# Kernel optimization log

Hardware: AMD Instinct MI355X
Metric: run time of the kernel (lower is better)

## Reference

```python
"""Hybrid streaming-encoder residual block: parallel token mixers with sigmoid-gated merge.

One trunk layer, repeated DEPTH times. All token mixers are chunk-causal (CHUNK = 64).
Each layer:
  adaLN modulation from the per-sequence conditioning vector c gives shift/scale/gate
  for the token-mixing sub-layer and the channel-mixing sub-layer.
  Token-mixing sub-layer on u = x*(1+scale)+shift:
    one combined input projection, columns partitioned into
      mixer A (LFM2-style short gated conv): B, C, h  -> y_A = B * causal_dwconv3(C * h)
      mixer B (DSA sparse attention): q, k, v (GQA, NoPE) + lightning indexer q_idx, k_idx, w_idx;
               each query keeps top-k keys by the indexer score among chunk-causal keys and
               attends over the gathered keys only
      branch gates g_A, g_B (per channel, from u)
    merged = sigmoid(g_A) * (y_A W_A) + sigmoid(g_B) * (y_B W_B); out = merged W_o
    x <- LayerNorm(alpha * x + (1 + gate) * out)             (DeepNorm post-norm)
  Channel-mixing sub-layer (ConvFFN gated MLP):
    [a, b] = u W_up; a = causal_dwconv3(a); y = (gelu(a) * b) W_down
    x <- LayerNorm(alpha * x + (1 + gate) * y)
Inputs: x (BATCH, SEQ, D_MODEL), c (BATCH, D_MODEL), per-layer weights stacked on a leading DEPTH axis.
Output: (BATCH, SEQ, D_MODEL).
"""
import jax, jax.numpy as jnp
from jax import lax
import numpy as np

D_MODEL = 2048
BATCH = 2
SEQ = 4096
DEPTH = 1

CHUNK = 64
CONV_W = 3
D_CONV = D_MODEL
N_HEADS = 16
N_KV_HEADS = 4
HEAD_DIM = 128
GROUP = N_HEADS // N_KV_HEADS
D_ATTN = N_HEADS * HEAD_DIM
D_KV = N_KV_HEADS * HEAD_DIM
IDX_HEADS = 16
IDX_DIM = 64
IDX_W_SCALE = (IDX_HEADS * IDX_DIM) ** -0.5
TOPK_MAX = 256
Q_BLOCK = 128
D_FF = 5632
ALPHA = (2.0 * DEPTH) ** 0.25
BETA = (8.0 * DEPTH) ** -0.25
LN_EPS = 1e-5
N_MOD = 6

_IN_SIZES = (D_CONV, D_CONV, D_CONV,
             D_ATTN, D_KV, D_KV,
             IDX_HEADS * IDX_DIM, IDX_DIM, IDX_HEADS,
             D_MODEL, D_MODEL)
D_IN = sum(_IN_SIZES)


def layer_norm(x, g, b):
    xf = x.astype(jnp.float32)
    mu = jnp.mean(xf, axis=-1, keepdims=True)
    var = jnp.mean(jnp.square(xf - mu), axis=-1, keepdims=True)
    y = (xf - mu) * lax.rsqrt(var + LN_EPS)
    return (y * g.astype(jnp.float32) + b.astype(jnp.float32)).astype(x.dtype)


def causal_dwconv(h, w):
    S = h.shape[1]
    hp = jnp.pad(h, ((0, 0), (CONV_W - 1, 0), (0, 0)))
    out = hp[:, 0:S] * w[0]
    for j in range(1, CONV_W):
        out = out + hp[:, j:j + S] * w[j]
    return out


def dsa_attention(q, k, v, q_idx, k_idx, w_idx):
    B, S = q.shape[0], q.shape[1]
    topk = min(TOPK_MAX, S // 4)
    nblk = S // Q_BLOCK
    key_pos = jnp.arange(S)
    f32 = jnp.float32
    k_idx32 = k_idx.astype(f32)

    def to_blocks(a):
        return jnp.swapaxes(a.reshape((B, nblk, Q_BLOCK) + a.shape[2:]), 0, 1)

    def block_fn(args):
        blk, qb, qib, wb = args
        q_pos = blk * Q_BLOCK + jnp.arange(Q_BLOCK)
        limit = (q_pos // CHUNK + 1) * CHUNK
        admissible = key_pos[None, :] < limit[:, None]
        dots = jnp.einsum('bqhd,bsd->bqhs', qib.astype(f32), k_idx32)
        score = jnp.einsum('bqh,bqhs->bqs', wb.astype(f32), jax.nn.relu(dots))
        score = jnp.where(admissible[None], score, -jnp.inf)
        _, sel = lax.top_k(score, topk)
        valid = sel < limit[None, :, None]
        ks = jax.vmap(lambda kb, ib: kb[ib])(k, sel)
        vs = jax.vmap(lambda vb, ib: vb[ib])(v, sel)
        qg = qb.reshape(B, Q_BLOCK, N_KV_HEADS, GROUP, HEAD_DIM)
        logits = jnp.einsum('bqngd,bqknd->bqngk', qg.astype(f32), ks.astype(f32)) * (HEAD_DIM ** -0.5)
        logits = jnp.where(valid[:, :, None, None, :], logits, -jnp.inf)
        p = jax.nn.softmax(logits, axis=-1)
        o = jnp.einsum('bqngk,bqknd->bqngd', p, vs.astype(f32))
        return o.reshape(B, Q_BLOCK, D_ATTN).astype(q.dtype)

    out = lax.map(block_fn, (jnp.arange(nblk), to_blocks(q), to_blocks(q_idx), to_blocks(w_idx)))
    return jnp.swapaxes(out, 0, 1).reshape(B, S, D_ATTN)


def setup_inputs(seed: int = 0) -> dict:
    key = jax.random.key(seed)
    ks = jax.random.split(key, 20)
    f32 = jnp.float32
    L = DEPTH

    def nrm(k, shape, scale):
        return jax.random.normal(k, shape, f32) * scale

    return {
        "x": nrm(ks[0], (BATCH, SEQ, D_MODEL), 1.0),
        "c": nrm(ks[1], (BATCH, D_MODEL), 1.0),
        "w_cond": nrm(ks[2], (L, D_MODEL, N_MOD * D_MODEL), 0.2 * D_MODEL ** -0.5),
        "b_cond": nrm(ks[3], (L, N_MOD * D_MODEL), 0.01),
        "w_in": nrm(ks[4], (L, D_MODEL, D_IN), D_MODEL ** -0.5),
        "conv_a": nrm(ks[5], (L, CONV_W, D_CONV), CONV_W ** -0.5),
        "idx_kn_g": 1.0 + nrm(ks[6], (L, IDX_DIM), 0.02),
        "idx_kn_b": nrm(ks[7], (L, IDX_DIM), 0.02),
        "w_a": nrm(ks[8], (L, D_CONV, D_MODEL), D_CONV ** -0.5),
        "w_b": nrm(ks[9], (L, D_ATTN, D_MODEL), D_ATTN ** -0.5),
        "w_o": nrm(ks[10], (L, D_MODEL, D_MODEL), BETA * D_MODEL ** -0.5),
        "ln1_g": 1.0 + nrm(ks[11], (L, D_MODEL), 0.02),
        "ln1_b": nrm(ks[12], (L, D_MODEL), 0.02),
        "w_up": nrm(ks[13], (L, D_MODEL, 2 * D_FF), D_MODEL ** -0.5),
        "conv_f": nrm(ks[14], (L, CONV_W, D_FF), CONV_W ** -0.5),
        "w_down": nrm(ks[15], (L, D_FF, D_MODEL), BETA * D_FF ** -0.5),
        "ln2_g": 1.0 + nrm(ks[16], (L, D_MODEL), 0.02),
        "ln2_b": nrm(ks[17], (L, D_MODEL), 0.02),
    }


def reference(x, c, w_cond, b_cond, w_in, conv_a, idx_kn_g, idx_kn_b, w_a, w_b, w_o,
              ln1_g, ln1_b, w_up, conv_f, w_down, ln2_g, ln2_b):
    B, S, D = x.shape
    offsets = [int(o) for o in np.cumsum(_IN_SIZES)[:-1]]
    c_act = jax.nn.silu(c)
    for l in range(DEPTH):
        mod = (jnp.einsum('bd,de->be', c_act, w_cond[l]) + b_cond[l])[:, None, :]
        sh_m, sc_m, g_m, sh_f, sc_f, g_f = jnp.split(mod, N_MOD, axis=-1)

        u = x * (1.0 + sc_m) + sh_m
        proj = jnp.einsum('bsd,de->bse', u, w_in[l])
        cb, cc, ch, q, k, v, qi, ki, wi, ga, gb = jnp.split(proj, offsets, axis=-1)

        y_a = cb * causal_dwconv(cc * ch, conv_a[l])

        ki = layer_norm(ki, idx_kn_g[l], idx_kn_b[l])
        y_b = dsa_attention(q.reshape(B, S, N_HEADS, HEAD_DIM),
                            k.reshape(B, S, N_KV_HEADS, HEAD_DIM),
                            v.reshape(B, S, N_KV_HEADS, HEAD_DIM),
                            qi.reshape(B, S, IDX_HEADS, IDX_DIM),
                            ki,
                            wi * IDX_W_SCALE)

        merged = (jax.nn.sigmoid(ga) * jnp.einsum('bsc,cd->bsd', y_a, w_a[l])
                  + jax.nn.sigmoid(gb) * jnp.einsum('bsc,cd->bsd', y_b, w_b[l]))
        mix_out = jnp.einsum('bsd,de->bse', merged, w_o[l])
        x = layer_norm(ALPHA * x + (1.0 + g_m) * mix_out, ln1_g[l], ln1_b[l])

        u = x * (1.0 + sc_f) + sh_f
        h_act, h_gate = jnp.split(jnp.einsum('bsd,df->bsf', u, w_up[l]), 2, axis=-1)
        h_act = causal_dwconv(h_act, conv_f[l])
        y = jnp.einsum('bsf,fd->bsd', jax.nn.gelu(h_act) * h_gate, w_down[l])
        x = layer_norm(ALPHA * x + (1.0 + g_f) * y, ln2_g[l], ln2_b[l])
    return x
```

## Files before the change

kernel.hip:

```cpp
#include <hip/hip_runtime.h>
#include <hip/hip_cooperative_groups.h>
#include <cstdio>
namespace cg = cooperative_groups;

#define LAS __attribute__((address_space(3)))
typedef unsigned short bf16_t;
typedef short bf16x8 __attribute__((ext_vector_type(8)));
typedef float f32x4 __attribute__((ext_vector_type(4)));
typedef float f32x16 __attribute__((ext_vector_type(16)));
typedef unsigned u32x4 __attribute__((ext_vector_type(4)));
typedef unsigned u32x2 __attribute__((ext_vector_type(2)));

constexpr int NB = 2, SEQ = 4096, DM = 2048, MT = NB * SEQ;
constexpr int NPROJ = 14592;
constexpr int DFF = 5632, NMOD = 12288;
constexpr float ALPHA = 1.189207115002721f;
constexpr float LN_EPS = 1e-5f;
constexpr int NWAVES = 8, NTHR = 512;
constexpr int LDS_BYTES = 147456;

constexpr size_t al256(size_t x) { return (x + 255) & ~(size_t)255; }
constexpr size_t WS_PART = 1u << 20;
constexpr size_t WS_MOD  = WS_PART + al256((size_t)8 * 2 * NMOD * 4);
constexpr size_t WS_WIN  = WS_MOD + al256((size_t)2 * NMOD * 4);
constexpr size_t WS_WA   = WS_WIN + (size_t)NPROJ * DM * 2;
constexpr size_t WS_WB   = WS_WA + (size_t)DM * DM * 2;
constexpr size_t WS_WO   = WS_WB + (size_t)DM * DM * 2;
constexpr size_t WS_WUP  = WS_WO + (size_t)DM * DM * 2;
constexpr size_t WS_WD   = WS_WUP + (size_t)2 * DFF * DM * 2;
constexpr size_t WS_U    = WS_WD + (size_t)DM * DFF * 2;
constexpr size_t ACT     = (size_t)MT * DM * 2;
constexpr size_t WS_CB   = WS_U + ACT;
constexpr size_t WS_CC   = WS_CB + ACT;
constexpr size_t WS_CH   = WS_CC + ACT;
constexpr size_t WS_Q    = WS_CH + ACT;
constexpr size_t WS_GA   = WS_Q + ACT;
constexpr size_t WS_GB   = WS_GA + ACT;
constexpr size_t WS_K    = WS_GB + ACT;
constexpr size_t WS_V    = WS_K + (size_t)MT * 512 * 2;
constexpr size_t WS_VT   = WS_V + (size_t)MT * 512 * 2;
constexpr size_t WS_QI   = WS_VT + (size_t)MT * 512 * 2;
constexpr size_t WS_KW   = WS_QI + (size_t)MT * 1024 * 2;
constexpr size_t WS_KIB  = WS_KW + (size_t)MT * 256 * 2;
constexpr size_t WS_WIF  = WS_KIB + (size_t)MT * 64 * 2;
constexpr size_t WS_MASK = WS_WIF + (size_t)MT * 16 * 4;
constexpr size_t WS_END  = WS_MASK + (size_t)MT * 64 * 8;
constexpr size_t WS_Z    = WS_CC;
constexpr size_t WS_HA   = WS_CB;
constexpr size_t WS_HG   = WS_CB + (size_t)MT * DFF * 2;
constexpr size_t WS_Z2   = WS_CB;
static_assert(WS_HG + (size_t)MT * DFF * 2 <= WS_K, "up-proj overlay fits in the proj region");

__device__ __forceinline__ unsigned cvt_pk_bf16(float lo, float hi) { unsigned r; asm volatile("v_cvt_pk_bf16_f32 %0, %1, %2" : "=v"(r) : "v"(lo), "v"(hi)); return r; }
__device__ __forceinline__ float bflo(unsigned w) { return __uint_as_float(w << 16); }
__device__ __forceinline__ float bfhi(unsigned w) { return __uint_as_float(w & 0xffff0000u); }
__device__ __forceinline__ float sigmoidf_(float g) { return __builtin_amdgcn_rcpf(1.0f + __expf(-g)); }
__device__ __forceinline__ float wave_sum(float v) {
#pragma unroll
    for (int o = 1; o < 64; o <<= 1) v += __shfl_xor(v, o);
    return v;
}

namespace pg8 {
constexpr int BM = 256, BK = 64, HALF = 128, HTB = HALF * BK * 2, STAGE_BYTES = 8 * HTB, NXCD = 8, WGM = 8;
__host__ __device__ __forceinline__ int lds_byte(int r, int c) { const int st = (r >> 4) * 2 + (c >> 5), rr = r & 15, cc = c & 31, ob = rr * 64 + cc * 2; return st * 1024 + (ob ^ (((ob >> 9) & 1) << 5)); }
// ... 140 lines not shown
    __device__ __forceinline__ void operator()(const AccT& acc, const pg8::Unit& u, int wr, int wc, int fr, int fq) const {
        bf16_t* base = (u.pn < 22) ? HA : HG; const int c0 = (u.pn < 22 ? u.pn : u.pn - 22) * 256;
        EPI_LOOP_BEGIN
            u32x4 w; w.x = cvt_pk_bf16(v0[0], v0[1]); w.y = cvt_pk_bf16(v0[2], v0[3]); w.z = cvt_pk_bf16(v1[0], v1[1]); w.w = cvt_pk_bf16(v1[2], v1[3]);
            *(u32x4*)(base + (size_t)row * DFF + c0 + ct) = w;
        EPI_LOOP_END
    }
};
struct EpiGate1 {
    const bf16_t* G; float* TMP;
    __device__ __forceinline__ void operator()(const AccT& acc, const pg8::Unit& u, int wr, int wc, int fr, int fq) const {
        EPI_LOOP_BEGIN
            const size_t off = (size_t)row * DM + u.pn * 256 + ct;
            const u32x4 g = *(const u32x4*)(G + off);
            f32x4 o0, o1;
            o0[0] = sigmoidf_(bflo(g.x)) * v0[0]; o0[1] = sigmoidf_(bfhi(g.x)) * v0[1]; o0[2] = sigmoidf_(bflo(g.y)) * v0[2]; o0[3] = sigmoidf_(bfhi(g.y)) * v0[3];
            o1[0] = sigmoidf_(bflo(g.z)) * v1[0]; o1[1] = sigmoidf_(bfhi(g.z)) * v1[1]; o1[2] = sigmoidf_(bflo(g.w)) * v1[2]; o1[3] = sigmoidf_(bfhi(g.w)) * v1[3];
            *(f32x4*)(TMP + off) = o0; *(f32x4*)(TMP + off + 4) = o1;
        EPI_LOOP_END
    }
};
struct EpiGate2 {
    const bf16_t* G; const float* TMP; bf16_t* OUT;
    __device__ __forceinline__ void operator()(const AccT& acc, const pg8::Unit& u, int wr, int wc, int fr, int fq) const {
        EPI_LOOP_BEGIN
            const size_t off = (size_t)row * DM + u.pn * 256 + ct;
            const u32x4 g = *(const u32x4*)(G + off);
            const f32x4 t0 = *(const f32x4*)(TMP + off), t1 = *(const f32x4*)(TMP + off + 4);
            f32x4 o0, o1;
            o0[0] = t0[0] + sigmoidf_(bflo(g.x)) * v0[0]; o0[1] = t0[1] + sigmoidf_(bfhi(g.x)) * v0[1]; o0[2] = t0[2] + sigmoidf_(bflo(g.y)) * v0[2]; o0[3] = t0[3] + sigmoidf_(bfhi(g.y)) * v0[3];
            o1[0] = t1[0] + sigmoidf_(bflo(g.z)) * v1[0]; o1[1] = t1[1] + sigmoidf_(bfhi(g.z)) * v1[1]; o1[2] = t1[2] + sigmoidf_(bflo(g.w)) * v1[2]; o1[3] = t1[3] + sigmoidf_(bfhi(g.w)) * v1[3];
            u32x4 w; w.x = cvt_pk_bf16(o0[0], o0[1]); w.y = cvt_pk_bf16(o0[2], o0[3]); w.z = cvt_pk_bf16(o1[0], o1[1]); w.w = cvt_pk_bf16(o1[2], o1[3]);
            *(u32x4*)(OUT + off) = w;
        EPI_LOOP_END
    }
};
struct EpiRes {
    const float* X; const float* gmod  ; float* Z;
    __device__ __forceinline__ void operator()(const AccT& acc, const pg8::Unit& u, int wr, int wc, int fr, int fq) const {
        const float* gm = gmod + (u.pm >= 16 ? NMOD : 0) + u.pn * 256;
        EPI_LOOP_BEGIN
            const size_t off = (size_t)row * DM + u.pn * 256 + ct;
            const f32x4 x0 = *(const f32x4*)(X + off), x1 = *(const f32x4*)(X + off + 4);
            const f32x4 g0 = *(const f32x4*)(gm + ct), g1 = *(const f32x4*)(gm + ct + 4);
            f32x4 o0, o1;
#pragma unroll
            for (int j = 0; j < 4; ++j) { o0[j] = ALPHA * x0[j] + (1.0f + g0[j]) * v0[j]; o1[j] = ALPHA * x1[j] + (1.0f + g1[j]) * v1[j]; }
            *(f32x4*)(Z + off) = o0; *(f32x4*)(Z + off + 4) = o1;
        EPI_LOOP_END
    }
};

template <bool WIN>
__device__ __forceinline__ void transpose_item(const float* W, int K, int N, int NP, bf16_t* WT, LAS float* scr, int item, int lane) {
    const int nblk = NP / 32, kb = item / nblk, nb = item % nblk, k0 = 64 * kb, n0 = 32 * nb;
    int np = n0 + (lane & 31), sc = np; bool valid = true;
    if (WIN) {
        if (np < 10240) sc = np;
        else if (np < 12288) sc = 10320 + (np - 10240);
        else if (np < 14336) sc = 12368 + (np - 12288);
        else if (np < 14416) sc = 10240 + (np - 14336);
        else { valid = false; sc = 0; }
    }
#pragma unroll 8
    for (int i = 0; i < 32; ++i) { const int kk = 2 * i + (lane >> 5); scr[kk * 33 + (lane & 31)] = valid ? W[(size_t)(k0 + kk) * N + sc] : 0.0f; }
    asm volatile("s_waitcnt lgkmcnt(0)" ::: "memory");
    const int c = lane & 7;
#pragma unroll
    for (int j = 0; j < 4; ++j) { const int n = (lane >> 3) + 8 * j; const LAS float* s = scr + (8 * c) * 33 + n;
        u32x4 o; o.x = cvt_pk_bf16(s[0 * 33], s[1 * 33]); o.y = cvt_pk_bf16(s[2 * 33], s[3 * 33]); o.z = cvt_pk_bf16(s[4 * 33], s[5 * 33]); o.w = cvt_pk_bf16(s[6 * 33], s[7 * 33]);
        *(u32x4*)(WT + (size_t)(n0 + n) * K + k0 + 8 * c) = o; }
    asm volatile("s_waitcnt lgkmcnt(0)" ::: "memory");
}

#define XB_TMO      128
#define XB_XCNT(j)  (256  + 64 * (j))
#define XB_XSUB(j)  (1280 + 64 * (j))
#define XB_XGEN(j)  (2304 + 64 * (j))
#define XB_TOP      3328
#define XB_TOPGEN   3392
#define XCD_BAR_WORDS 3456
#define XB_SPIN_CAP (1u << 20)
__device__ __forceinline__ unsigned xb_ld(unsigned* p)              { return __hip_atomic_load(p, __ATOMIC_RELAXED, __HIP_MEMORY_SCOPE_AGENT); }
__device__ __forceinline__ unsigned xb_add(unsigned* p, unsigned v) { return __hip_atomic_fetch_add(p, v, __ATOMIC_RELAXED, __HIP_MEMORY_SCOPE_AGENT); }
__device__ __forceinline__ unsigned xb_xcc_id() { return (unsigned)__builtin_amdgcn_s_getreg((3 << 11) | 20) & 0xFu; }
#define XB_SPIN(cond, bar) do { unsigned _sp = 0; while (cond) { __builtin_amdgcn_s_sleep(1); \
    if ((++_sp & 255u) == 0u) { if (xb_ld(&(bar)[XB_TMO])) break; if (_sp > XB_SPIN_CAP) { atomicAdd(&(bar)[XB_TMO], 1u); break; } } } } while (0)
struct XcdBarrier { unsigned* bar; unsigned x; volatile LAS unsigned* st; };
__device__ __forceinline__ XcdBarrier xcd_barrier_post(unsigned* bar, volatile LAS unsigned* st) {
    XcdBarrier b; b.bar = bar; b.x = xb_xcc_id(); b.st = st;
    if (threadIdx.x == 0) (void)xb_add(&bar[XB_XCNT(b.x)], 1u);
    return b;
}
__device__ __forceinline__ void xcd_barrier_complete(unsigned* bar, unsigned x, unsigned& nloc, unsigned& nx) {
    const unsigned G = gridDim.x * gridDim.y * gridDim.z;
    unsigned sum, cnt, mine, sp = 0u;
    for (;;) {
        sum = 0u; cnt = 0u; mine = 0u;
#pragma unroll
        for (unsigned j = 0; j < 16; ++j) { const unsigned c = xb_ld(&bar[XB_XCNT(j)]); sum += c; cnt += (c > 0u) ? 1u : 0u; mine = (j == x) ? c : mine; }
        if (sum == G) break;
        __builtin_amdgcn_s_sleep(1);
        if ((++sp & 255u) == 0u) { if (xb_ld(&bar[XB_TMO])) break; if (sp > XB_SPIN_CAP) { atomicAdd(&bar[XB_TMO], 1u); break; } }
    }
    nloc = mine > 0u ? mine : 1u; nx = cnt > 0u ? cnt : 1u;
}
__device__ __forceinline__ void xcd_barrier(const XcdBarrier& b) {
    asm volatile("s_waitcnt vmcnt(0)" ::: "memory");
    __syncthreads();
    if (threadIdx.x == 0) {
        unsigned* bar = b.bar;
        __builtin_amdgcn_s_waitcnt(0);
        unsigned nloc = b.st[0], nx = b.st[1];
        if (nloc == 0u) { xcd_barrier_complete(bar, b.x, nloc, nx); b.st[0] = nloc; b.st[1] = nx; }
        const unsigned old = xb_add(&bar[XB_XSUB(b.x)], 1u);
        const unsigned gen = old / nloc;
        if (old + 1u == (gen + 1u) * nloc) {
            __builtin_amdgcn_fence(__ATOMIC_RELEASE, "agent");
            asm volatile("s_waitcnt vmcnt(0)" ::: "memory");
            const unsigned og = xb_add(&bar[XB_TOP], 1u);
            const unsigned tg = og / nx;
            if (og + 1u == (tg + 1u) * nx) xb_add(&bar[XB_TOPGEN], 1u);
            else XB_SPIN(xb_ld(&bar[XB_TOPGEN]) == tg, bar);
            __builtin_amdgcn_fence(__ATOMIC_ACQUIRE, "agent");
            xb_add(&bar[XB_XGEN(b.x)], 1u);
            asm volatile("s_waitcnt vmcnt(0)" ::: "memory");
        } else {
            XB_SPIN(xb_ld(&bar[XB_XGEN(b.x)]) == gen, bar);
            __builtin_amdgcn_fence(__ATOMIC_ACQUIRE, "agent");
            asm volatile("s_waitcnt vmcnt(0)" ::: "memory");
        }
    }
    __syncthreads();
}

struct Args { const float* in[18]; float* out; unsigned char* ws; };

__global__ void __launch_bounds__(NTHR, 2) fwd_megakernel(Args args) {
    extern __shared__ __attribute__((aligned(16))) unsigned char lds_raw[];
    LAS unsigned char* lds = (LAS unsigned char*)lds_raw;
    cg::grid_group grid = cg::this_grid();
    const int tid = threadIdx.x, lane = tid & 63, wave = __builtin_amdgcn_readfirstlane(tid >> 6);
    const int G = gridDim.x, bx = blockIdx.x;
    const int vcu = (G % 8 == 0) ? (bx % 8) * (G / 8) + bx / 8 : bx;
    const int gw = vcu * NWAVES + wave, NGW = G * NWAVES;
    const int gtid = vcu * NTHR + tid, NGT = G * NTHR;

    const float* x = args.in[0]; const float* cvec = args.in[1]; const float* w_cond = args.in[2]; const float* b_cond = args.in[3];
    const float* w_in = args.in[4]; const float* conv_a = args.in[5]; const float* kn_g = args.in[6]; const float* kn_b = args.in[7];
    const float* w_a = args.in[8]; const float* w_b = args.in[9]; const float* w_o = args.in[10]; const float* ln1_g = args.in[11]; const float* ln1_b = args.in[12];
    const float* w_up = args.in[13]; const float* conv_f = args.in[14]; const float* w_down = args.in[15]; const float* ln2_g = args.in[16]; const float* ln2_b = args.in[17];
    float* out = args.out; unsigned char* ws = args.ws;
    float* PART = (float*)(ws + WS_PART); float* MOD = (float*)(ws + WS_MOD);
    bf16_t* WIN_T = (bf16_t*)(ws + WS_WIN); bf16_t* WA_T = (bf16_t*)(ws + WS_WA); bf16_t* WB_T = (bf16_t*)(ws + WS_WB); bf16_t* WO_T = (bf16_t*)(ws + WS_WO);
    bf16_t* WUP_T = (bf16_t*)(ws + WS_WUP); bf16_t* WD_T = (bf16_t*)(ws + WS_WD);
    bf16_t* U = (bf16_t*)(ws + WS_U);
    bf16_t* CB = (bf16_t*)(ws + WS_CB); bf16_t* CC = (bf16_t*)(ws + WS_CC); bf16_t* CH = (bf16_t*)(ws + WS_CH); bf16_t* Q = (bf16_t*)(ws + WS_Q);
    bf16_t* GA = (bf16_t*)(ws + WS_GA); bf16_t* GB = (bf16_t*)(ws + WS_GB); bf16_t* KB = (bf16_t*)(ws + WS_K); bf16_t* VB = (bf16_t*)(ws + WS_V);
    bf16_t* VT = (bf16_t*)(ws + WS_VT); bf16_t* QI = (bf16_t*)(ws + WS_QI); bf16_t* KW = (bf16_t*)(ws + WS_KW); bf16_t* KIB = (bf16_t*)(ws + WS_KIB);
    float* WIF = (float*)(ws + WS_WIF); unsigned long long* MASK = (unsigned long long*)(ws + WS_MASK);
    float* Z = (float*)(ws + WS_Z); float* Z2 = (float*)(ws + WS_Z2); bf16_t* HA = (bf16_t*)(ws + WS_HA); bf16_t* HG = (bf16_t*)(ws + WS_HG);
    float* X1 = out; float* TMP = out;
    unsigned* BARW = (unsigned*)ws;
    volatile LAS unsigned* bst = (volatile LAS unsigned*)(lds + 131072);
    if (tid < 2) bst[tid] = 0u;
    if (bx == 0) for (int i = tid; i < XCD_BAR_WORDS; i += NTHR) __hip_atomic_store(BARW + i, 0u, __ATOMIC_RELAXED, __HIP_MEMORY_SCOPE_AGENT);

    {
        LAS float* cact = (LAS float*)lds;
        for (int i = tid; i < 2 * DM; i += NTHR) { const float c = cvec[i]; cact[i] = c / (1.0f + __expf(-c)); }
        __syncthreads();
        for (int item = gw; item < 8 * 192; item += NGW) {
            const int kc = item / 192, cb = item % 192, col = cb * 64 + (lane & 15) * 4, kq = lane >> 4;
            f32x4 a0 = {0.f, 0.f, 0.f, 0.f}, a1 = {0.f, 0.f, 0.f, 0.f};
            const float* wp = w_cond + (size_t)(kc * 256 + kq) * NMOD + col;
#pragma unroll 8
            for (int i = 0; i < 64; ++i) { const f32x4 w = *(const f32x4*)(wp + (size_t)(4 * i) * NMOD); const int k = kc * 256 + kq + 4 * i;
                const float s0 = cact[k], s1 = cact[DM + k]; a0 += s0 * w; a1 += s1 * w; }
#pragma unroll
            for (int j = 0; j < 4; ++j) { a0[j] += __shfl_xor(a0[j], 16); a0[j] += __shfl_xor(a0[j], 32); a1[j] += __shfl_xor(a1[j], 16); a1[j] += __shfl_xor(a1[j], 32); }
            if (lane < 16) { *(f32x4*)(PART + (size_t)(kc * 2 + 0) * NMOD + col) = a0; *(f32x4*)(PART + (size_t)(kc * 2 + 1) * NMOD + col) = a1; }
        }
        LAS float* scr = (LAS float*)(lds + 16384 + wave * 8448);
        for (int it = gw; it < 32 * (NPROJ / 32); it += NGW) transpose_item<true>(w_in, DM, 14416, NPROJ, WIN_T, scr, it, lane);
    }
    grid.sync();
    const XcdBarrier xbar = xcd_barrier_post(BARW, bst);

    {
        for (int idx = gtid; idx < 2 * NMOD; idx += NGT) { const int b = idx / NMOD, e = idx % NMOD; float s = b_cond[e];
#pragma unroll
            for (int kc = 0; kc < 8; ++kc) s += PART[(size_t)(kc * 2 + b) * NMOD + e];
            MOD[idx] = s; }
        for (int rb = vcu; rb < MT / 32; rb += G) {
            const int b = rb >> 7, col = (tid & 255) * 8, r0 = rb * 32 + (tid >> 8) * 16;
            f32x4 sh0 = *(const f32x4*)(b_cond + col), sh1 = *(const f32x4*)(b_cond + col + 4), sc0 = *(const f32x4*)(b_cond + DM + col), sc1 = *(const f32x4*)(b_cond + DM + col + 4);
#pragma unroll
            for (int kc = 0; kc < 8; ++kc) { const float* p = PART + (size_t)(kc * 2 + b) * NMOD + col;
                sh0 += *(const f32x4*)(p); sh1 += *(const f32x4*)(p + 4); sc0 += *(const f32x4*)(p + DM); sc1 += *(const f32x4*)(p + DM + 4); }
#pragma unroll 4
            for (int r = 0; r < 16; ++r) { const size_t off = (size_t)(r0 + r) * DM + col;
                const f32x4 x0 = *(const f32x4*)(x + off), x1 = *(const f32x4*)(x + off + 4);
                f32x4 u0, u1;
#pragma unroll
                for (int j = 0; j < 4; ++j) { u0[j] = x0[j] * (1.0f + sc0[j]) + sh0[j]; u1[j] = x1[j] * (1.0f + sc1[j]) + sh1[j]; }
                u32x4 w; w.x = cvt_pk_bf16(u0[0], u0[1]); w.y = cvt_pk_bf16(u0[2], u0[3]); w.z = cvt_pk_bf16(u1[0], u1[1]); w.w = cvt_pk_bf16(u1[2], u1[3]);
                *(u32x4*)(U + off) = w; }
        }
        LAS float* scr = (LAS float*)(lds + wave * 8448);
        constexpr int I_SQ = 32 * 64, I_UP = 32 * 352, I_DN = 88 * 64;
        for (int it = gw; it < 3 * I_SQ + I_UP + I_DN; it += NGW) {
            int r = it;
            if (r < I_SQ) { transpose_item<false>(w_a, DM, DM, DM, WA_T, scr, r, lane); continue; } r -= I_SQ;
            if (r < I_SQ) { transpose_item<false>(w_b, DM, DM, DM, WB_T, scr, r, lane); continue; } r -= I_SQ;
            if (r < I_SQ) { transpose_item<false>(w_o, DM, DM, DM, WO_T, scr, r, lane); continue; } r -= I_SQ;
            if (r < I_UP) { transpose_item<false>(w_up, DM, 2 * DFF, 2 * DFF, WUP_T, scr, r, lane); continue; } r -= I_UP;
            transpose_item<false>(w_down, DFF, DM, DM, WD_T, scr, r, lane);
        }
    }
    xcd_barrier(xbar);

    {
        pg8::Gemm g{U, WIN_T, MT, NPROJ, DM}; pg8::StaticOrder S; S.init(MT, NPROJ, G, bx);
        EpiProj E{ws};
        pg8::gemm_phase<EpiProj>(lds, g, S, E);
    }
    xcd_barrier(xbar);

    {
        for (int un = gtid; un < (MT / 16) * 256; un += NGT) {
            const int cg8 = un & 255, rb = un >> 8, col = cg8 * 8, m0 = rb * 16, t0 = m0 & (SEQ - 1);
            float w0[8], w1[8], w2[8], p1[8], p2[8];
#pragma unroll
            for (int j = 0; j < 8; ++j) { w0[j] = conv_a[col + j]; w1[j] = conv_a[DM + col + j]; w2[j] = conv_a[2 * DM + col + j]; p1[j] = 0.f; p2[j] = 0.f; }
            if (t0 != 0) {
                const u32x4 c2 = *(const u32x4*)(CC + (size_t)(m0 - 2) * DM + col), h2 = *(const u32x4*)(CH + (size_t)(m0 - 2) * DM + col);
                const u32x4 c1 = *(const u32x4*)(CC + (size_t)(m0 - 1) * DM + col), h1 = *(const u32x4*)(CH + (size_t)(m0 - 1) * DM + col);
#pragma unroll
                for (int j = 0; j < 4; ++j) { p2[2 * j] = bflo(c2[j]) * bflo(h2[j]); p2[2 * j + 1] = bfhi(c2[j]) * bfhi(h2[j]); p1[2 * j] = bflo(c1[j]) * bflo(h1[j]); p1[2 * j + 1] = bfhi(c1[j]) * bfhi(h1[j]); }
            }
#pragma unroll 4
            for (int r = 0; r < 16; ++r) { const size_t off = (size_t)(m0 + r) * DM + col;
                const u32x4 cc = *(const u32x4*)(CC + off), ch = *(const u32x4*)(CH + off), cb = *(const u32x4*)(CB + off);
                float p0[8], y[8];
#pragma unroll
                for (int j = 0; j < 4; ++j) { p0[2 * j] = bflo(cc[j]) * bflo(ch[j]); p0[2 * j + 1] = bfhi(cc[j]) * bfhi(ch[j]); }
#pragma unroll
                for (int j = 0; j < 8; ++j) { const float cv = w0[j] * p2[j] + w1[j] * p1[j] + w2[j] * p0[j]; const float cbv = (j & 1) ? bfhi(cb[j >> 1]) : bflo(cb[j >> 1]); y[j] = cbv * cv; p2[j] = p1[j]; p1[j] = p0[j]; }
                u32x4 w; w.x = cvt_pk_bf16(y[0], y[1]); w.y = cvt_pk_bf16(y[2], y[3]); w.z = cvt_pk_bf16(y[4], y[5]); w.w = cvt_pk_bf16(y[6], y[7]);
                *(u32x4*)(CB + off) = w; }
        }
        for (int un = vcu; un < NB * 4 * 64; un += G) {
            const int sb = un & 63, n = (un >> 6) & 3, b = un >> 8;
            LAS unsigned short* tl = (LAS unsigned short*)lds;
            __syncthreads();
#pragma unroll
            for (int j = 0; j < 2; ++j) { const int q = tid + 512 * j, row = q >> 4, ch = q & 15;
                const u32x4 v = *(const u32x4*)(VB + (size_t)(b * SEQ + sb * 64 + row) * 512 + n * 128 + ch * 8);
                LAS unsigned* d = (LAS unsigned*)(tl + row * 130 + ch * 8); d[0] = v.x; d[1] = v.y; d[2] = v.z; d[3] = v.w; }
            __syncthreads();
#pragma unroll
            for (int j = 0; j < 2; ++j) { const int q = tid + 512 * j, s8 = q & 7, d = q >> 3;
                unsigned e[8];
#pragma unroll
                for (int k = 0; k < 8; ++k) e[k] = tl[(s8 * 8 + k) * 130 + d];
                u32x4 w; w.x = e[0] | (e[1] << 16); w.y = e[2] | (e[3] << 16); w.z = e[4] | (e[5] << 16); w.w = e[6] | (e[7] << 16);
                *(u32x4*)(VT + ((size_t)((b * 4 + n) * 128 + d)) * SEQ + sb * 64 + s8 * 8) = w; }
        }
        __syncthreads();
        for (int m = gtid; m < MT; m += NGT) {
            float v[64]; float s = 0.f;
#pragma unroll
            for (int j = 0; j < 8; ++j) { const u32x4 w = *(const u32x4*)(KW + (size_t)m * 256 + j * 8);
#pragma unroll
                for (int k = 0; k < 4; ++k) { v[j * 8 + 2 * k] = bflo(w[k]); v[j * 8 + 2 * k + 1] = bfhi(w[k]); } }
#pragma unroll
            for (int j = 0; j < 64; ++j) s += v[j];
            const float mu = s * (1.0f / 64.0f); float s2 = 0.f;
#pragma unroll
            for (int j = 0; j < 64; ++j) { v[j] -= mu; s2 += v[j] * v[j]; }
            const float rstd = rsqrtf(s2 * (1.0f / 64.0f) + LN_EPS);
#pragma unroll
            for (int j = 0; j < 8; ++j) { u32x4 w;
#pragma unroll
                for (int k = 0; k < 4; ++k) { const int e = j * 8 + 2 * k; w[k] = cvt_pk_bf16(v[e] * rstd * kn_g[e] + kn_b[e], v[e + 1] * rstd * kn_g[e + 1] + kn_b[e + 1]); }
                *(u32x4*)(KIB + (size_t)m * 64 + j * 8) = w; }
#pragma unroll
            for (int j = 0; j < 2; ++j) { const u32x4 w = *(const u32x4*)(KW + (size_t)m * 256 + 64 + j * 8);
                f32x4 a, b2; a[0] = bflo(w.x); a[1] = bfhi(w.x); a[2] = bflo(w.y); a[3] = bfhi(w.y); b2[0] = bflo(w.z); b2[1] = bfhi(w.z); b2[2] = bflo(w.w); b2[3] = bfhi(w.w);
                *(f32x4*)(WIF + (size_t)m * 16 + j * 8) = a; *(f32x4*)(WIF + (size_t)m * 16 + j * 8 + 4) = b2; }
        }
    }
    xcd_barrier(xbar);

    for (int wq = gw; wq < 2048; wq += NGW) {
        const int c0 = wq >> 5, jt = wq & 31;
        for (int r = 0; r < 4; ++r) {
            const int b = r & 1, hh = r >> 1, tok = jt + 32 * hh, c = hh ? 63 - c0 : c0;
            const int m = b * SEQ + 64 * c + tok, nblk = c + 1;
            const bf16_t* qp = QI + (size_t)m * 1024 + (lane & 15) * 64 + (lane >> 4) * 8;
            const bf16x8 a0 = *(const bf16x8*)(qp), a1 = *(const bf16x8*)(qp + 32);
            const f32x4 w4 = *(const f32x4*)(WIF + (size_t)m * 16 + (lane >> 4) * 4);
            const bool b0 = (lane & 16) != 0, b1 = (lane & 32) != 0;
            unsigned sc[64];
            const bf16_t* kbase = KIB + (size_t)(b * SEQ + (lane & 15)) * 64 + (lane >> 4) * 8;
#pragma unroll
            for (int i = 0; i < 64; ++i) {
                unsigned key = 0u;
                if (i < nblk) {
                    float v[4];
#pragma unroll
                    for (int g = 0; g < 4; ++g) {
                        const bf16_t* kp = kbase + (size_t)(64 * i + 16 * g) * 64;
                        const bf16x8 k0 = *(const bf16x8*)(kp), k1 = *(const bf16x8*)(kp + 32);
                        f32x4 acc = {0.f, 0.f, 0.f, 0.f};
                        acc = __builtin_amdgcn_mfma_f32_16x16x32_bf16(a0, k0, acc, 0, 0, 0);
                        acc = __builtin_amdgcn_mfma_f32_16x16x32_bf16(a1, k1, acc, 0, 0, 0);
                        v[g] = w4[0] * fmaxf(acc[0], 0.f) + w4[1] * fmaxf(acc[1], 0.f) + w4[2] * fmaxf(acc[2], 0.f) + w4[3] * fmaxf(acc[3], 0.f);
                    }
                    const float s0 = b0 ? v[0] : v[1], s1 = b0 ? v[2] : v[3];
                    const float r0 = __shfl_xor(s0, 16), r1 = __shfl_xor(s1, 16);
                    const float t0 = (b0 ? v[1] : v[0]) + r0, t1 = (b0 ? v[3] : v[2]) + r1;
                    const float s2 = b1 ? t0 : t1;
                    const float r2 = __shfl_xor(s2, 32);
                    const float fin = (b1 ? t1 : t0) + r2;
                    const unsigned ub = __float_as_uint(fin);
                    key = (ub & 0x80000000u) ? ~ub : (ub | 0x80000000u);
                }
                sc[i] = key;
            }
            unsigned long long myword = 0ull;
            if (nblk <= 4) {
                if (lane < nblk) myword = ~0ull;
            } else {
                unsigned T = 0u;
                for (int bit = 31; bit >= 0; --bit) {
                    const unsigned cand = T | (1u << bit);
                    int cnt = 0;
#pragma unroll
                    for (int g8 = 0; g8 < 8; ++g8) {
                        if (g8 * 8 < nblk) {
#pragma unroll
                            for (int e = 0; e < 8; ++e) cnt += __popcll(__ballot(sc[g8 * 8 + e] >= cand));
                        }
                    }
                    if (cnt >= 256) T = cand;
                }
                int cgt = 0;
#pragma unroll
                for (int i = 0; i < 64; ++i) cgt += __popcll(__ballot(sc[i] > T));
                int need = 256 - cgt;
#pragma unroll
                for (int i = 0; i < 64; ++i) {
                    if (i < nblk) {
                        const unsigned long long gt = __ballot(sc[i] > T), eq = __ballot(sc[i] == T);
                        unsigned long long sel = 0ull;
                        if (eq != 0ull && need > 0) {
                            const int ne = __popcll(eq);
                            if (ne <= need) { sel = eq; need -= ne; }
                            else { unsigned long long tmp = eq; for (int k = 0; k < need; ++k) { const unsigned long long low = tmp & (0ull - tmp); sel |= low; tmp ^= low; } need = 0; }
                        }
                        const unsigned long long word = gt | sel;
                        if (lane == i) myword = word;
                    }
                }
            }
            MASK[(size_t)m * 64 + lane] = myword;
        }
    }
    xcd_barrier(xbar);

    for (int it0 = vcu; it0 < 256; it0 += G) {
        const int cc0 = it0 & 31, n = (it0 >> 5) & 3, b = it0 >> 7;
        for (int half = 0; half < 2; ++half) {
            const int c = half ? 63 - cc0 : cc0, nblk = c + 1;
            const int h = lane >> 5, r = lane & 31;
            const int hq = 4 * n + (wave >> 1), th = wave & 1;
            const int mq = b * SEQ + 64 * c + 32 * th + r;
            bf16x8 qf[8];
            { const bf16_t* qp = Q + (size_t)mq * DM + hq * 128 + 8 * h;
#pragma unroll
              for (int ks = 0; ks < 8; ++ks) qf[ks] = *(const bf16x8*)(qp + ks * 16); }
            f32x16 o[4];
#pragma unroll
            for (int dt = 0; dt < 4; ++dt)
#pragma unroll
                for (int i = 0; i < 16; ++i) o[dt][i] = 0.f;
            float mrun = -INFINITY, lrun = 0.f;
            const int kq0 = tid, kq1 = tid + 512;
            const bf16_t* ksrc0 = KB + (size_t)(b * SEQ + (kq0 >> 4)) * 512 + n * 128 + (kq0 & 15) * 8;
            const bf16_t* ksrc1 = KB + (size_t)(b * SEQ + (kq1 >> 4)) * 512 + n * 128 + (kq1 & 15) * 8;
            const int kd0 = (kq0 >> 4) * 272 + (kq0 & 15) * 16, kd1 = (kq1 >> 4) * 272 + (kq1 & 15) * 16;
            const bf16_t* vsrc0 = VT + ((size_t)((b * 4 + n) * 128 + (kq0 >> 3))) * SEQ + (kq0 & 7) * 8;
            const bf16_t* vsrc1 = VT + ((size_t)((b * 4 + n) * 128 + (kq1 >> 3))) * SEQ + (kq1 & 7) * 8;
            const int vd0 = 17408 + (kq0 >> 3) * 136 + (kq0 & 7) * 16, vd1 = 17408 + (kq1 >> 3) * 136 + (kq1 & 7) * 16;
            u32x4 pk0, pk1, pv0, pv1;
            pk0 = *(const u32x4*)(ksrc0); pk1 = *(const u32x4*)(ksrc1); pv0 = *(const u32x4*)(vsrc0); pv1 = *(const u32x4*)(vsrc1);
            {
                *(LAS u32x4*)(lds + kd0) = pk0; *(LAS u32x4*)(lds + kd1) = pk1;
                *(LAS u32x2*)(lds + vd0) = (u32x2){pv0.x, pv0.y}; *(LAS u32x2*)(lds + vd0 + 8) = (u32x2){pv0.z, pv0.w};
                *(LAS u32x2*)(lds + vd1) = (u32x2){pv1.x, pv1.y}; *(LAS u32x2*)(lds + vd1 + 8) = (u32x2){pv1.z, pv1.w};
            }
            __syncthreads();
            const unsigned long long* mrow = MASK + (size_t)mq * 64;
            for (int kt = 0; kt < nblk; ++kt) {
                const int buf = (kt & 1) * 34816;
                const bool more = (kt + 1 < nblk);
                if (more) { const size_t ko = (size_t)(kt + 1) * 64 * 512, vo = (size_t)(kt + 1) * 64;
                    pk0 = *(const u32x4*)(ksrc0 + ko); pk1 = *(const u32x4*)(ksrc1 + ko); pv0 = *(const u32x4*)(vsrc0 + vo); pv1 = *(const u32x4*)(vsrc1 + vo); }
                const unsigned long long mw = mrow[kt];
                f32x16 st[2];
#pragma unroll
                for (int sub = 0; sub < 2; ++sub) {
#pragma unroll
                    for (int i = 0; i < 16; ++i) st[sub][i] = 0.f;
                    const LAS unsigned char* kb = lds + buf + (32 * sub + r) * 272 + h * 16;
#pragma unroll
                    for (int ks = 0; ks < 8; ++ks) { const bf16x8 kf = *(const LAS bf16x8*)(kb + ks * 32);
                        st[sub] = __builtin_amdgcn_mfma_f32_32x32x16_bf16(kf, qf[ks], st[sub], 0, 0, 0); }
                }
                constexpr float CSC = 0.08838834764831845f * 1.4426950408889634f;
                float mx = -INFINITY;
#pragma unroll
                for (int sub = 0; sub < 2; ++sub) { const unsigned w = (unsigned)(sub ? (mw >> 32) : (mw & 0xffffffffull)) >> (4 * h);
#pragma unroll
                    for (int i = 0; i < 16; ++i) { const int pos = (i & 3) + 8 * (i >> 2);
                        const float sv = ((w >> pos) & 1u) ? st[sub][i] * CSC : -INFINITY; st[sub][i] = sv; mx = fmaxf(mx, sv); } }
                mx = fmaxf(mx, __shfl_xor(mx, 32));
                const float mnew = fmaxf(mrun, mx), msafe = (mnew == -INFINITY) ? 0.f : mnew;
                const float alpha = __builtin_amdgcn_exp2f(mrun - msafe);
                float ls = 0.f;
#pragma unroll
                for (int sub = 0; sub < 2; ++sub)
#pragma unroll
                    for (int i = 0; i < 16; ++i) { const float p = __builtin_amdgcn_exp2f(st[sub][i] - msafe); st[sub][i] = p; ls += p; }
                lrun = lrun * alpha + ls; mrun = mnew;
#pragma unroll
                for (int dt = 0; dt < 4; ++dt)
#pragma unroll
                    for (int i = 0; i < 16; ++i) o[dt][i] *= alpha;
#pragma unroll
                for (int sub = 0; sub < 2; ++sub)
#pragma unroll
                    for (int s = 0; s < 2; ++s) {
                        u32x4 pw; pw.x = cvt_pk_bf16(st[sub][8 * s + 0], st[sub][8 * s + 1]); pw.y = cvt_pk_bf16(st[sub][8 * s + 2], st[sub][8 * s + 3]);
                        pw.z = cvt_pk_bf16(st[sub][8 * s + 4], st[sub][8 * s + 5]); pw.w = cvt_pk_bf16(st[sub][8 * s + 6], st[sub][8 * s + 7]);
                        const bf16x8 pf = __builtin_bit_cast(bf16x8, pw);
#pragma unroll
                        for (int dt = 0; dt < 4; ++dt) {
                            const LAS unsigned char* vp = lds + buf + 17408 + (32 * dt + r) * 136 + (32 * sub + 16 * s + 4 * h) * 2;
                            const u32x2 lo = *(const LAS u32x2*)(vp), hi = *(const LAS u32x2*)(vp + 16);
                            const u32x4 vw = {lo.x, lo.y, hi.x, hi.y};
                            o[dt] = __builtin_amdgcn_mfma_f32_32x32x16_bf16(__builtin_bit_cast(bf16x8, vw), pf, o[dt], 0, 0, 0);
                        }
                    }
                if (more) { const int nb2 = ((kt + 1) & 1) * 34816;
                    *(LAS u32x4*)(lds + nb2 + kd0) = pk0; *(LAS u32x4*)(lds + nb2 + kd1) = pk1;
                    *(LAS u32x2*)(lds + nb2 + vd0) = (u32x2){pv0.x, pv0.y}; *(LAS u32x2*)(lds + nb2 + vd0 + 8) = (u32x2){pv0.z, pv0.w};
                    *(LAS u32x2*)(lds + nb2 + vd1) = (u32x2){pv1.x, pv1.y}; *(LAS u32x2*)(lds + nb2 + vd1 + 8) = (u32x2){pv1.z, pv1.w}; }
                __syncthreads();
            }
            const float ltot = lrun + __shfl_xor(lrun, 32);
            const float inv = 1.0f / ltot;
            bf16_t* op = Q + (size_t)mq * DM + hq * 128 + 4 * h;
#pragma unroll
            for (int dt = 0; dt < 4; ++dt)
#pragma unroll
                for (int g4 = 0; g4 < 4; ++g4) {
                    u32x2 w; w.x = cvt_pk_bf16(o[dt][4 * g4 + 0] * inv, o[dt][4 * g4 + 1] * inv); w.y = cvt_pk_bf16(o[dt][4 * g4 + 2] * inv, o[dt][4 * g4 + 3] * inv);
                    *(u32x2*)(op + 32 * dt + 8 * g4) = w; }
        }
    }
    xcd_barrier(xbar);

    {
        pg8::StaticOrder S; S.init(MT, DM, G, bx);
        { pg8::Gemm g{CB, WA_T, MT, DM, DM}; EpiGate1 E{GA, TMP}; pg8::gemm_phase<EpiGate1>(lds, g, S, E); }
        { pg8::Gemm g{Q, WB_T, MT, DM, DM}; EpiGate2 E{GB, TMP, U}; pg8::gemm_phase<EpiGate2>(lds, g, S, E); }
    }
    xcd_barrier(xbar);

    {
        pg8::Gemm g{U, WO_T, MT, DM, DM}; pg8::StaticOrder S; S.init(MT, DM, G, bx);
        EpiRes E{x, MOD + 2 * DM, Z};
        pg8::gemm_phase<EpiRes>(lds, g, S, E);
    }
    xcd_barrier(xbar);

    for (int m = gw; m < MT; m += NGW) {
        const int b = m >> 12;
        const float* zr = Z + (size_t)m * DM;
        f32x4 v[8]; float s = 0.f;
#pragma unroll
        for (int j = 0; j < 8; ++j) { v[j] = *(const f32x4*)(zr + j * 256 + lane * 4); s += (v[j][0] + v[j][1]) + (v[j][2] + v[j][3]); }
        const float mu = wave_sum(s) * (1.0f / DM); float s2 = 0.f;
#pragma unroll
        for (int j = 0; j < 8; ++j) { v[j] = v[j] - mu; s2 += (v[j][0] * v[j][0] + v[j][1] * v[j][1]) + (v[j][2] * v[j][2] + v[j][3] * v[j][3]); }
        const float rstd = rsqrtf(wave_sum(s2) * (1.0f / DM) + LN_EPS);
        const float* shf = MOD + (size_t)b * NMOD + 3 * DM; const float* scf = MOD + (size_t)b * NMOD + 4 * DM;
#pragma unroll
        for (int j = 0; j < 8; ++j) { const int col = j * 256 + lane * 4;
            const f32x4 gg = *(const f32x4*)(ln1_g + col), bb = *(const f32x4*)(ln1_b + col), sc4 = *(const f32x4*)(scf + col), sh4 = *(const f32x4*)(shf + col);
            f32x4 y, uu;
#pragma unroll
            for (int k = 0; k < 4; ++k) { y[k] = v[j][k] * rstd * gg[k] + bb[k]; uu[k] = y[k] * (1.0f + sc4[k]) + sh4[k]; }
            *(f32x4*)(X1 + (size_t)m * DM + col) = y;
            u32x2 w; w.x = cvt_pk_bf16(uu[0], uu[1]); w.y = cvt_pk_bf16(uu[2], uu[3]);
            *(u32x2*)(U + (size_t)m * DM + col) = w; }
    }
    xcd_barrier(xbar);

    {
        pg8::Gemm g{U, WUP_T, MT, 2 * DFF, DM}; pg8::StaticOrder S; S.init(MT, 2 * DFF, G, bx);
        EpiUp E{HA, HG};
        pg8::gemm_phase<EpiUp>(lds, g, S, E);
    }
    xcd_barrier(xbar);

    for (int un = gtid; un < (MT / 16) * (DFF / 8); un += NGT) {
        const int cg8 = un % (DFF / 8), rb = un / (DFF / 8), col = cg8 * 8, m0 = rb * 16, t0 = m0 & (SEQ - 1);
        float w0[8], w1[8], w2[8], p1[8], p2[8];
#pragma unroll
        for (int j = 0; j < 8; ++j) { w0[j] = conv_f[col + j]; w1[j] = conv_f[DFF + col + j]; w2[j] = conv_f[2 * DFF + col + j]; p1[j] = 0.f; p2[j] = 0.f; }
        if (t0 != 0) {
            const u32x4 a2 = *(const u32x4*)(HA + (size_t)(m0 - 2) * DFF + col), a1 = *(const u32x4*)(HA + (size_t)(m0 - 1) * DFF + col);
#pragma unroll
// ... 66 lines not shown
```

Measured before the change: 2.107 ms.

## Vectorize weight transposes, overlap rest with projection GEMM tail, stage indexer keys in LDS

```diff
diff --git a/kernel.hip b/kernel.hip
--- a/kernel.hip
+++ b/kernel.hip
@@ -11,6 +11,18 @@
 typedef unsigned u32x4 __attribute__((ext_vector_type(4)));
 typedef unsigned u32x2 __attribute__((ext_vector_type(2)));
 
+#ifndef REP_P0
+#define REP_P0 1
+#endif
+#ifndef REP_P1
+#define REP_P1 1
+#endif
+#ifndef REP_P4
+#define REP_P4 1
+#endif
+#ifndef REP_P5
+#define REP_P5 1
+#endif
 constexpr int NB = 2, SEQ = 4096, DM = 2048, MT = NB * SEQ;
 constexpr int NPROJ = 14592;
 constexpr int DFF = 5632, NMOD = 12288;
@@ -257,9 +269,10 @@
 };
 
 template <bool WIN>
-__device__ __forceinline__ void transpose_item(const float* W, int K, int N, int NP, bf16_t* WT, LAS float* scr, int item, int lane) {
-    const int nblk = NP / 32, kb = item / nblk, nb = item % nblk, k0 = 64 * kb, n0 = 32 * nb;
-    int np = n0 + (lane & 31), sc = np; bool valid = true;
+__device__ __forceinline__ void transpose_item(const float* W, int K, int N, int NP, bf16_t* WT, LAS unsigned* scr, int item, int lane) {
+    const int nblk = NP / 64, kb = item / nblk, nb = item % nblk, k0 = 64 * kb, n0 = 64 * nb;
+    const int cl = lane & 15, kr = lane >> 4;
+    const int np = n0 + 4 * cl; int sc = np; bool valid = true;
     if (WIN) {
         if (np < 10240) sc = np;
         else if (np < 12288) sc = 10320 + (np - 10240);
@@ -267,15 +280,35 @@
         else if (np < 14416) sc = 10240 + (np - 14336);
         else { valid = false; sc = 0; }
     }
-#pragma unroll 8
-    for (int i = 0; i < 32; ++i) { const int kk = 2 * i + (lane >> 5); scr[kk * 33 + (lane & 31)] = valid ? W[(size_t)(k0 + kk) * N + sc] : 0.0f; }
+    const float* src = W + (size_t)(k0 + 2 * kr) * N + sc;
+    f32x4 va[8], vb[8];
+#pragma unroll
+    for (int i = 0; i < 8; ++i) {
+        va[i] = *(const f32x4*)(src + (size_t)(8 * i) * N); vb[i] = *(const f32x4*)(src + (size_t)(8 * i + 1) * N);
+        if (WIN && !valid) { va[i] = (f32x4){0.f, 0.f, 0.f, 0.f}; vb[i] = va[i]; } }
+#pragma unroll
+    for (int i = 0; i < 8; ++i)
+#pragma unroll
+        for (int j = 0; j < 4; ++j) scr[(4 * i + kr) * 65 + 4 * cl + j] = cvt_pk_bf16(va[i][j], vb[i][j]);
     asm volatile("s_waitcnt lgkmcnt(0)" ::: "memory");
     const int c = lane & 7;
 #pragma unroll
-    for (int j = 0; j < 4; ++j) { const int n = (lane >> 3) + 8 * j; const LAS float* s = scr + (8 * c) * 33 + n;
-        u32x4 o; o.x = cvt_pk_bf16(s[0 * 33], s[1 * 33]); o.y = cvt_pk_bf16(s[2 * 33], s[3 * 33]); o.z = cvt_pk_bf16(s[4 * 33], s[5 * 33]); o.w = cvt_pk_bf16(s[6 * 33], s[7 * 33]);
+    for (int j = 0; j < 8; ++j) { const int n = (lane >> 3) + 8 * j; const LAS unsigned* s = scr + (4 * c) * 65 + n;
+        u32x4 o; o.x = s[0]; o.y = s[65]; o.z = s[130]; o.w = s[195];
         *(u32x4*)(WT + (size_t)(n0 + n) * K + k0 + 8 * c) = o; }
     asm volatile("s_waitcnt lgkmcnt(0)" ::: "memory");
+}
+__device__ __forceinline__ void transpose_rest(const float* w_a, const float* w_b, const float* w_o, const float* w_up, const float* w_down,
+                                               bf16_t* WA_T, bf16_t* WB_T, bf16_t* WO_T, bf16_t* WUP_T, bf16_t* WD_T, LAS unsigned* scr, int w, int nw, int lane) {
+    constexpr int I_SQ = 32 * 32, I_UP = 32 * 176, I_DN = 88 * 32;
+    for (int it = w; it < 3 * I_SQ + I_UP + I_DN; it += nw) {
+        int r = it;
+        if (r < I_SQ) { transpose_item<false>(w_a, DM, DM, DM, WA_T, scr, r, lane); continue; } r -= I_SQ;
+        if (r < I_SQ) { transpose_item<false>(w_b, DM, DM, DM, WB_T, scr, r, lane); continue; } r -= I_SQ;
+        if (r < I_SQ) { transpose_item<false>(w_o, DM, DM, DM, WO_T, scr, r, lane); continue; } r -= I_SQ;
+        if (r < I_UP) { transpose_item<false>(w_up, DM, 2 * DFF, 2 * DFF, WUP_T, scr, r, lane); continue; } r -= I_UP;
+        transpose_item<false>(w_down, DFF, DM, DM, WD_T, scr, r, lane);
+    }
 }
 
 #define XB_TMO      128
@@ -371,6 +404,7 @@
     if (tid < 2) bst[tid] = 0u;
     if (bx == 0) for (int i = tid; i < XCD_BAR_WORDS; i += NTHR) __hip_atomic_store(BARW + i, 0u, __ATOMIC_RELAXED, __HIP_MEMORY_SCOPE_AGENT);
 
+    for (int rep_ = 0; rep_ < REP_P0; ++rep_) {
     {
         LAS float* cact = (LAS float*)lds;
         for (int i = tid; i < 2 * DM; i += NTHR) { const float c = cvec[i]; cact[i] = c / (1.0f + __expf(-c)); }
@@ -386,12 +420,15 @@
             for (int j = 0; j < 4; ++j) { a0[j] += __shfl_xor(a0[j], 16); a0[j] += __shfl_xor(a0[j], 32); a1[j] += __shfl_xor(a1[j], 16); a1[j] += __shfl_xor(a1[j], 32); }
             if (lane < 16) { *(f32x4*)(PART + (size_t)(kc * 2 + 0) * NMOD + col) = a0; *(f32x4*)(PART + (size_t)(kc * 2 + 1) * NMOD + col) = a1; }
         }
-        LAS float* scr = (LAS float*)(lds + 16384 + wave * 8448);
-        for (int it = gw; it < 32 * (NPROJ / 32); it += NGW) transpose_item<true>(w_in, DM, 14416, NPROJ, WIN_T, scr, it, lane);
+        LAS unsigned* scr = (LAS unsigned*)(lds + 16384 + wave * 8448);
+        for (int it = gw; it < 32 * (NPROJ / 64); it += NGW) transpose_item<true>(w_in, DM, 14416, NPROJ, WIN_T, scr, it, lane);
+    }
+    __syncthreads();
     }
     grid.sync();
     const XcdBarrier xbar = xcd_barrier_post(BARW, bst);
 
+    for (int rep_ = 0; rep_ < REP_P1; ++rep_) {
     {
         for (int idx = gtid; idx < 2 * NMOD; idx += NGT) { const int b = idx / NMOD, e = idx % NMOD; float s = b_cond[e];
 #pragma unroll
@@ -412,21 +449,18 @@
                 u32x4 w; w.x = cvt_pk_bf16(u0[0], u0[1]); w.y = cvt_pk_bf16(u0[2], u0[3]); w.z = cvt_pk_bf16(u1[0], u1[1]); w.w = cvt_pk_bf16(u1[2], u1[3]);
                 *(u32x4*)(U + off) = w; }
         }
-        LAS float* scr = (LAS float*)(lds + wave * 8448);
-        constexpr int I_SQ = 32 * 64, I_UP = 32 * 352, I_DN = 88 * 64;
-        for (int it = gw; it < 3 * I_SQ + I_UP + I_DN; it += NGW) {
-            int r = it;
-            if (r < I_SQ) { transpose_item<false>(w_a, DM, DM, DM, WA_T, scr, r, lane); continue; } r -= I_SQ;
-            if (r < I_SQ) { transpose_item<false>(w_b, DM, DM, DM, WB_T, scr, r, lane); continue; } r -= I_SQ;
-            if (r < I_SQ) { transpose_item<false>(w_o, DM, DM, DM, WO_T, scr, r, lane); continue; } r -= I_SQ;
-            if (r < I_UP) { transpose_item<false>(w_up, DM, 2 * DFF, 2 * DFF, WUP_T, scr, r, lane); continue; } r -= I_UP;
-            transpose_item<false>(w_down, DFF, DM, DM, WD_T, scr, r, lane);
-        }
-    }
-    xcd_barrier(xbar);
+    }
+    xcd_barrier(xbar);
+    }
 
     {
         pg8::Gemm g{U, WIN_T, MT, NPROJ, DM}; pg8::StaticOrder S; S.init(MT, NPROJ, G, bx);
+        { pg8::Unit tu; const int nfull = (MT / 256) * (NPROJ / 256) - 7 * G;
+          if (nfull > 0 && nfull < G && !S.next(7, tu)) { LAS unsigned* scr = (LAS unsigned*)(lds + wave * 8448);
+              transpose_rest(w_a, w_b, w_o, w_up, w_down, WA_T, WB_T, WO_T, WUP_T, WD_T, scr, (bx - nfull) * NWAVES + wave, (G - nfull) * NWAVES, lane); }
+          else if (!(nfull > 0 && nfull < G)) { LAS unsigned* scr = (LAS unsigned*)(lds + wave * 8448);
+              transpose_rest(w_a, w_b, w_o, w_up, w_down, WA_T, WB_T, WO_T, WUP_T, WD_T, scr, gw, NGW, lane); } }
+        __syncthreads();
         EpiProj E{ws};
         pg8::gemm_phase<EpiProj>(lds, g, S, E);
     }
@@ -498,41 +532,68 @@
     }
     xcd_barrier(xbar);
 
-    for (int wq = gw; wq < 2048; wq += NGW) {
-        const int c0 = wq >> 5, jt = wq & 31;
+    for (int rep_ = 0; rep_ < REP_P4; ++rep_) {
+    for (int blk = vcu; blk < 256; blk += G) {
+        const int c0 = blk >> 2, jt = (blk & 3) * 8 + wave;
         for (int r = 0; r < 4; ++r) {
             const int b = r & 1, hh = r >> 1, tok = jt + 32 * hh, c = hh ? 63 - c0 : c0;
-            const int m = b * SEQ + 64 * c + tok, nblk = c + 1;
-            const bf16_t* qp = QI + (size_t)m * 1024 + (lane & 15) * 64 + (lane >> 4) * 8;
+            const int m = b * SEQ + 64 * c + tok, nblk = c + 1, ntile = (nblk + 3) >> 2;
+            const int kk = lane & 15, quad = lane >> 4;
+            const bf16_t* qp = QI + (size_t)m * 1024 + kk * 64 + quad * 8;
             const bf16x8 a0 = *(const bf16x8*)(qp), a1 = *(const bf16x8*)(qp + 32);
-            const f32x4 w4 = *(const f32x4*)(WIF + (size_t)m * 16 + (lane >> 4) * 4);
+            const f32x4 w4 = *(const f32x4*)(WIF + (size_t)m * 16 + quad * 4);
             const bool b0 = (lane & 16) != 0, b1 = (lane & 32) != 0;
             unsigned sc[64];
-            const bf16_t* kbase = KIB + (size_t)(b * SEQ + (lane & 15)) * 64 + (lane >> 4) * 8;
-#pragma unroll
-            for (int i = 0; i < 64; ++i) {
-                unsigned key = 0u;
-                if (i < nblk) {
-                    float v[4];
-#pragma unroll
-                    for (int g = 0; g < 4; ++g) {
-                        const bf16_t* kp = kbase + (size_t)(64 * i + 16 * g) * 64;
-                        const bf16x8 k0 = *(const bf16x8*)(kp), k1 = *(const bf16x8*)(kp + 32);
-                        f32x4 acc = {0.f, 0.f, 0.f, 0.f};
-                        acc = __builtin_amdgcn_mfma_f32_16x16x32_bf16(a0, k0, acc, 0, 0, 0);
-                        acc = __builtin_amdgcn_mfma_f32_16x16x32_bf16(a1, k1, acc, 0, 0, 0);
-                        v[g] = w4[0] * fmaxf(acc[0], 0.f) + w4[1] * fmaxf(acc[1], 0.f) + w4[2] * fmaxf(acc[2], 0.f) + w4[3] * fmaxf(acc[3], 0.f);
+            const bf16_t* ksrc = KIB + (size_t)(b * SEQ) * 64 + (size_t)tid * 8;
+            int kdst[4];
+#pragma unroll
+            for (int j = 0; j < 4; ++j) { const int q = tid + 512 * j, key = q >> 3, ch = q & 7; kdst[j] = key * 128 + ((ch ^ (key & 7)) << 4); }
+            const int rd0 = kk * 128 + (((quad) ^ (kk & 7)) << 4), rd1 = kk * 128 + (((quad + 4) ^ (kk & 7)) << 4);
+            u32x4 pf[4];
+#pragma unroll
+            for (int j = 0; j < 4; ++j) pf[j] = *(const u32x4*)(ksrc + (size_t)j * 4096);
+#pragma unroll
+            for (int j = 0; j < 4; ++j) *(LAS u32x4*)(lds + kdst[j]) = pf[j];
+            __syncthreads();
+#pragma unroll
+            for (int tile = 0; tile < 16; ++tile) {
+                if (tile < ntile) {
+                    const int buf = (tile & 1) * 32768;
+                    const bool more = (tile + 1 < ntile);
+                    if (more) {
+#pragma unroll
+                        for (int j = 0; j < 4; ++j) pf[j] = *(const u32x4*)(ksrc + (size_t)(tile + 1) * 16384 + (size_t)j * 4096); }
+#pragma unroll
+                    for (int ii = 0; ii < 4; ++ii) {
+                        const int i = 4 * tile + ii;
+                        float v[4];
+#pragma unroll
+                        for (int g = 0; g < 4; ++g) {
+                            const LAS unsigned char* kp = lds + buf + (64 * ii + 16 * g) * 128;
+                            const bf16x8 k0 = *(const LAS bf16x8*)(kp + rd0), k1 = *(const LAS bf16x8*)(kp + rd1);
+                            f32x4 acc = {0.f, 0.f, 0.f, 0.f};
+                            acc = __builtin_amdgcn_mfma_f32_16x16x32_bf16(a0, k0, acc, 0, 0, 0);
+                            acc = __builtin_amdgcn_mfma_f32_16x16x32_bf16(a1, k1, acc, 0, 0, 0);
+                            v[g] = w4[0] * fmaxf(acc[0], 0.f) + w4[1] * fmaxf(acc[1], 0.f) + w4[2] * fmaxf(acc[2], 0.f) + w4[3] * fmaxf(acc[3], 0.f);
+                        }
+                        const float s0 = b0 ? v[0] : v[1], s1 = b0 ? v[2] : v[3];
+                        const float r0 = __shfl_xor(s0, 16), r1 = __shfl_xor(s1, 16);
+                        const float t0 = (b0 ? v[1] : v[0]) + r0, t1 = (b0 ? v[3] : v[2]) + r1;
+                        const float s2 = b1 ? t0 : t1;
+                        const float r2 = __shfl_xor(s2, 32);
+                        const float fin = (b1 ? t1 : t0) + r2;
+                        const unsigned ub = __float_as_uint(fin);
+                        const unsigned key = (ub & 0x80000000u) ? ~ub : (ub | 0x80000000u);
+                        sc[i] = (i < nblk) ? key : 0u;
                     }
-                    const float s0 = b0 ? v[0] : v[1], s1 = b0 ? v[2] : v[3];
-                    const float r0 = __shfl_xor(s0, 16), r1 = __shfl_xor(s1, 16);
-                    const float t0 = (b0 ? v[1] : v[0]) + r0, t1 = (b0 ? v[3] : v[2]) + r1;
-                    const float s2 = b1 ? t0 : t1;
-                    const float r2 = __shfl_xor(s2, 32);
-                    const float fin = (b1 ? t1 : t0) + r2;
-                    const unsigned ub = __float_as_uint(fin);
-                    key = (ub & 0x80000000u) ? ~ub : (ub | 0x80000000u);
+                    if (more) { const int nb2 = ((tile + 1) & 1) * 32768;
+#pragma unroll
+                        for (int j = 0; j < 4; ++j) *(LAS u32x4*)(lds + nb2 + kdst[j]) = pf[j]; }
+                    __syncthreads();
+                } else {
+#pragma unroll
+                    for (int ii = 0; ii < 4; ++ii) sc[4 * tile + ii] = 0u;
                 }
-                sc[i] = key;
             }
             unsigned long long myword = 0ull;
             if (nblk <= 4) {
@@ -574,7 +635,9 @@
         }
     }
     xcd_barrier(xbar);
-
+    }
+
+    for (int rep_ = 0; rep_ < REP_P5; ++rep_) {
     for (int it0 = vcu; it0 < 256; it0 += G) {
         const int cc0 = it0 & 31, n = (it0 >> 5) & 3, b = it0 >> 7;
         for (int half = 0; half < 2; ++half) {
@@ -667,7 +730,7 @@
             }
             const float ltot = lrun + __shfl_xor(lrun, 32);
             const float inv = 1.0f / ltot;
-            bf16_t* op = Q + (size_t)mq * DM + hq * 128 + 4 * h;
+            bf16_t* op = (rep_ + 1 < REP_P5 ? (bf16_t*)Z : Q) + (size_t)mq * DM + hq * 128 + 4 * h;
 #pragma unroll
             for (int dt = 0; dt < 4; ++dt)
 #pragma unroll
@@ -677,6 +740,7 @@
         }
     }
     xcd_barrier(xbar);
+    }
 
     {
         pg8::StaticOrder S; S.init(MT, DM, G, bx);
```

Result: faster. 1.896 ms (-10.0%).
